# Kernel optimization log

Measured on AMD Instinct MI355X. Metric: run time of the kernel, lower is better.

## Reference

```python
import jax, jax.numpy as jnp
from jax import lax
import numpy as np

D_MODEL = 2048
BATCH = 4
SEQ = 4096
DEPTH = 4

PLE_DIM = 256
D_FF = 4 * D_MODEL
EPS = 1e-6
NEG = -1e30
FORCE_BONUS = 1e6

LRU_WIDTH = D_MODEL // 2
LRU_HEADS = 16
LRU_HEAD_DIM = LRU_WIDTH // LRU_HEADS
CONV_WIDTH = 4
LRU_C = 8.0
POOL_WIDTH = D_MODEL // 2
POOL_WINDOWS = (2, 4, 8, 16)
POOL_GROUPS = len(POOL_WINDOWS)
POOL_GROUP_DIM = POOL_WIDTH // POOL_GROUPS
AB_IN = 2 * LRU_WIDTH + POOL_WIDTH
AB_MIX = LRU_WIDTH + POOL_WIDTH

N_HEADS = 16
HEAD_DIM = D_MODEL // N_HEADS
N_KV = 4
HPG = N_HEADS // N_KV
KV_WIDTH = N_KV * HEAD_DIM
CMP_LEN = 32
CMP_STRIDE = 16
CMP_HIDDEN = 512
SEL_LEN = 64
SEL_TOPN = 16
WINDOW = 512
N_BRANCH = 3
Q_BLOCK = 32
C_MIX = N_HEADS * HEAD_DIM
C_IN = C_MIX + 6 * KV_WIDTH + N_BRANCH * N_HEADS

N_EVEN = (DEPTH + 1) // 2
N_ODD = DEPTH // 2


def rmsnorm(x, g):
    xf = x.astype(jnp.float32)
    y = xf * lax.rsqrt(jnp.mean(xf * xf, axis=-1, keepdims=True) + EPS)
    return (y * g.astype(jnp.float32)).astype(x.dtype)


def alibi_slopes():
    h = jnp.arange(1, N_HEADS + 1, dtype=jnp.float32)
    return jnp.exp2(-8.0 * h / N_HEADS).reshape(N_KV, HPG)


def causal_conv(x, w, b):
    S = x.shape[1]
    xp = jnp.pad(x, ((0, 0), (CONV_WIDTH - 1, 0), (0, 0)))
    out = b
    for k in range(CONV_WIDTH):
        out = out + xp[:, k:k + S] * w[k]
    return out


def _lin_combine(c1, c2):
    a1, b1 = c1
    a2, b2 = c2
    return a1 * a2, a2 * b1 + b2


def rg_lru(x, w_r, b_r, w_i, b_i, lam):
    B, S, W = x.shape
    xf = x.astype(jnp.float32)
    xh = xf.reshape(B, S, LRU_HEADS, LRU_HEAD_DIM)
    r = jax.nn.sigmoid(jnp.einsum('bshi,hij->bshj', xh, w_r.astype(jnp.float32)).reshape(B, S, W) + b_r.astype(jnp.float32))
    i = jax.nn.sigmoid(jnp.einsum('bshi,hij->bshj', xh, w_i.astype(jnp.float32)).reshape(B, S, W) + b_i.astype(jnp.float32))
    log_a = -LRU_C * r * jax.nn.softplus(-lam.astype(jnp.float32))
    a = jnp.exp(log_a)
    bvals = jnp.sqrt(-jnp.expm1(2.0 * log_a)) * (i * xf)
    _, h = lax.associative_scan(_lin_combine, (a, bvals), axis=1)
    return h.astype(x.dtype)


def pool_mixer(u, w, scale):
    B, S, _ = u.shape
    ug = u.astype(jnp.float32).reshape(B, S, POOL_GROUPS, POOL_GROUP_DIM)
    cs = jnp.cumsum(ug, axis=1)
    t = jnp.arange(S)
    outs = []
    for g, win in enumerate(POOL_WINDOWS):
        c = cs[:, :, g]
        prev = jnp.pad(c, ((0, 0), (win, 0), (0, 0)))[:, :S]
        cnt = jnp.minimum(t + 1, win).astype(jnp.float32)[None, :, None]
        outs.append((c - prev) / cnt - ug[:, :, g])
    d = jnp.stack(outs, axis=2)
    y = jnp.einsum('bsgi,gij->bsgj', d, w.astype(jnp.float32)).reshape(B, S, POOL_WIDTH)
    return (y * scale.astype(jnp.float32)).astype(u.dtype)


def ab_mixer(hn, w_in, conv_w, conv_b, w_r, b_r, w_i, b_i, lam, pool_w, pool_scale, w_out):
    z = hn @ w_in
    xr, gate, u = jnp.split(z, [LRU_WIDTH, 2 * LRU_WIDTH], axis=-1)
    xr = causal_conv(xr, conv_w, conv_b)
    y_lru = rg_lru(xr, w_r, b_r, w_i, b_i, lam) * jax.nn.gelu(gate)
    y_pool = pool_mixer(u, pool_w, pool_scale)
    return jnp.concatenate([y_lru, y_pool], axis=-1) @ w_out


def compress(kv, pos, w1, w2):
    S = kv.shape[1]
    n_cmp = (S - CMP_LEN) // CMP_STRIDE + 1
    idx = jnp.arange(n_cmp)[:, None] * CMP_STRIDE + jnp.arange(CMP_LEN)[None, :]
    blocks = kv[:, idx] + pos[None, None, :, None, :]
    hid = jax.nn.gelu(jnp.einsum('bnlgd,ldf->bngf', blocks, w1))
    return jnp.einsum('bngf,fd->bngd', hid, w2)


def nsa_mixer(hn, w_in, pos_k, w1_k, w2_k, pos_v, w1_v, w2_v, w_out):
    B, S, _ = hn.shape
    z = hn @ w_in
    splits = np.cumsum([C_MIX] + [KV_WIDTH] * 6).tolist()
    q, kc, vc, ks, vs, kw, vw, gl = jnp.split(z, splits, axis=-1)
    q = q.reshape(B, S, N_KV, HPG, HEAD_DIM) * (HEAD_DIM ** -0.5)
    kv_shape = (B, S, N_KV, HEAD_DIM)
    kc, vc, ks, vs, kw, vw = [a.reshape(kv_shape) for a in (kc, vc, ks, vs, kw, vw)]
    gates = jax.nn.sigmoid(gl.astype(jnp.float32)).reshape(B, S, N_BRANCH, N_KV, HPG)

    k_cmp = compress(kc, pos_k, w1_k, w2_k).astype(jnp.float32)
    v_cmp = compress(vc, pos_v, w1_v, w2_v).astype(jnp.float32)
    n_cmp = k_cmp.shape[1]
    n_sel = S // SEL_LEN
    top_n = min(SEL_TOPN, n_sel)
    cmp_start = jnp.arange(n_cmp) * CMP_STRIDE
    cmp_end = cmp_start + CMP_LEN - 1
    sel_start = jnp.arange(n_sel) * SEL_LEN
    ov = ((cmp_start[:, None] < sel_start[None, :] + SEL_LEN) & (cmp_start[:, None] + CMP_LEN > sel_start[None, :])).astype(jnp.float32)
    ks_blocks = ks.reshape(B, n_sel, SEL_LEN, N_KV, HEAD_DIM).transpose(0, 3, 1, 2, 4)
    vs_blocks = vs.reshape(B, n_sel, SEL_LEN, N_KV, HEAD_DIM).transpose(0, 3, 1, 2, 4)
    kw_pad = jnp.pad(kw, ((0, 0), (WINDOW, 0), (0, 0), (0, 0)))
    vw_pad = jnp.pad(vw, ((0, 0), (WINDOW, 0), (0, 0), (0, 0)))
    slopes = alibi_slopes()
    n_qblk = S // Q_BLOCK
    q_blocks = q.reshape(B, n_qblk, Q_BLOCK, N_KV, HPG, HEAD_DIM).swapaxes(0, 1)
    g_blocks = gates.reshape(B, n_qblk, Q_BLOCK, N_BRANCH, N_KV, HPG).swapaxes(0, 1)
    bi = jnp.arange(B)[:, None, None, None]
    gi = jnp.arange(N_KV)[None, :, None, None]
    jj = jnp.arange(n_sel)

    def one_block(args):
        blk, qb, gb = args
        t0 = blk * Q_BLOCK
        t = t0 + jnp.arange(Q_BLOCK)
        qf = qb.astype(jnp.float32)
        dist_c = (t[:, None] - cmp_end[None, :]).astype(jnp.float32)
        valid_c = dist_c >= 0
        s_c = jnp.einsum('bqghd,bngd->bghqn', qf, k_cmp) - slopes[None, :, :, None, None] * dist_c
        s_c = jnp.where(valid_c, s_c, NEG)
        p_c = jnp.where(valid_c, jax.nn.softmax(s_c, axis=-1), 0.0)
        o_c = jnp.einsum('bghqn,bngd->bqghd', p_c, v_cmp)
        imp = jnp.einsum('bghqn,nm->bgqm', p_c, ov)
        cur = t // SEL_LEN
        forced = (jj[None, :] == 0) | (jj[None, :] == cur[:, None]) | (jj[None, :] == cur[:, None] - 1)
        causal_s = sel_start[None, :] <= t[:, None]
        imp = jnp.where(forced, imp + FORCE_BONUS, imp)
        imp = jnp.where(causal_s, imp, NEG)
        _, idx = lax.top_k(imp, top_n)
        k_g = ks_blocks[bi, gi, idx].astype(jnp.float32)
        v_g = vs_blocks[bi, gi, idx].astype(jnp.float32)
        pos = idx[..., None] * SEL_LEN + jnp.arange(SEL_LEN)
        dist_s = (t[None, None, :, None, None] - pos).astype(jnp.float32)[:, :, None]
        s_s = jnp.einsum('bqghd,bgqnkd->bghqnk', qf, k_g) - slopes[None, :, :, None, None, None] * dist_s
        s_s = jnp.where(dist_s >= 0, s_s, NEG).reshape(B, N_KV, HPG, Q_BLOCK, top_n * SEL_LEN)
        p_s = jax.nn.softmax(s_s, axis=-1).reshape(B, N_KV, HPG, Q_BLOCK, top_n, SEL_LEN)
        o_s = jnp.einsum('bghqnk,bgqnkd->bqghd', p_s, v_g)
        kwb = lax.dynamic_slice_in_dim(kw_pad, t0, WINDOW + Q_BLOCK, axis=1).astype(jnp.float32)
        vwb = lax.dynamic_slice_in_dim(vw_pad, t0, WINDOW + Q_BLOCK, axis=1).astype(jnp.float32)
        s_pos = t0 - WINDOW + jnp.arange(WINDOW + Q_BLOCK)
        dist_w = t[:, None] - s_pos[None, :]
        valid_w = (dist_w >= 0) & (dist_w < WINDOW) & (s_pos[None, :] >= 0)
        s_w = jnp.einsum('bqghd,bkgd->bghqk', qf, kwb) - slopes[None, :, :, None, None] * dist_w.astype(jnp.float32)
        p_w = jax.nn.softmax(jnp.where(valid_w, s_w, NEG), axis=-1)
        o_w = jnp.einsum('bghqk,bkgd->bqghd', p_w, vwb)
        o = gb[:, :, 0, :, :, None] * o_c + gb[:, :, 1, :, :, None] * o_s + gb[:, :, 2, :, :, None] * o_w
        return o.astype(hn.dtype)

    o = lax.map(one_block, (jnp.arange(n_qblk), q_blocks, g_blocks))
    o = o.swapaxes(0, 1).reshape(B, S, C_MIX)
    return o @ w_out


def setup_inputs(seed: int = 0) -> dict:
    key = jax.random.key(seed)
    keys = iter(jax.random.split(key, 48))

    def nrm(shape, scale):
        return jax.random.normal(next(keys), shape, jnp.float32) * scale

    def gain(shape):
        return 1.0 + nrm(shape, 0.05)

    u = jax.random.uniform(next(keys), (N_EVEN, LRU_WIDTH), jnp.float32, 0.9, 0.999)
    s = u ** (1.0 / LRU_C)
    lam = jnp.log(s) - jnp.log1p(-s)
    return {
        'x': nrm((BATCH, SEQ, D_MODEL), 1.0),
        'p': nrm((DEPTH, BATCH, SEQ, PLE_DIM), 1.0),
        'ln_mix_g': gain((DEPTH, D_MODEL)),
        'ab_w_in': nrm((N_EVEN, D_MODEL, AB_IN), D_MODEL ** -0.5),
        'ab_conv_w': nrm((N_EVEN, CONV_WIDTH, LRU_WIDTH), CONV_WIDTH ** -0.5),
        'ab_conv_b': nrm((N_EVEN, LRU_WIDTH), 0.01),
        'ab_w_rgate': nrm((N_EVEN, LRU_HEADS, LRU_HEAD_DIM, LRU_HEAD_DIM), LRU_HEAD_DIM ** -0.5),
        'ab_b_rgate': nrm((N_EVEN, LRU_WIDTH), 0.1),
        'ab_w_igate': nrm((N_EVEN, LRU_HEADS, LRU_HEAD_DIM, LRU_HEAD_DIM), LRU_HEAD_DIM ** -0.5),
        'ab_b_igate': nrm((N_EVEN, LRU_WIDTH), 0.1),
        'ab_lambda': lam,
        'ab_pool_w': nrm((N_EVEN, POOL_GROUPS, POOL_GROUP_DIM, POOL_GROUP_DIM), POOL_GROUP_DIM ** -0.5),
        'ab_pool_scale': gain((N_EVEN, POOL_WIDTH)),
        'ab_w_out': nrm((N_EVEN, AB_MIX, D_MODEL), AB_MIX ** -0.5),
        'c_w_in': nrm((N_ODD, D_MODEL, C_IN), D_MODEL ** -0.5),
        'c_cmp_pos_k': nrm((N_ODD, CMP_LEN, HEAD_DIM), 0.02),
        'c_cmp_w1_k': nrm((N_ODD, CMP_LEN, HEAD_DIM, CMP_HIDDEN), (CMP_LEN * HEAD_DIM) ** -0.5),
        'c_cmp_w2_k': nrm((N_ODD, CMP_HIDDEN, HEAD_DIM), CMP_HIDDEN ** -0.5),
        'c_cmp_pos_v': nrm((N_ODD, CMP_LEN, HEAD_DIM), 0.02),
        'c_cmp_w1_v': nrm((N_ODD, CMP_LEN, HEAD_DIM, CMP_HIDDEN), (CMP_LEN * HEAD_DIM) ** -0.5),
        'c_cmp_w2_v': nrm((N_ODD, CMP_HIDDEN, HEAD_DIM), CMP_HIDDEN ** -0.5),
        'c_w_out': nrm((N_ODD, C_MIX, D_MODEL), C_MIX ** -0.5),
        'ln_mlp_g': gain((DEPTH, D_MODEL)),
        'mlp_w_up': nrm((DEPTH, D_MODEL, D_FF), D_MODEL ** -0.5),
# ... rest of the reference not shown
```

## Files before the change

kernel.hip:

```cpp
#include <hip/hip_runtime.h>
#include <hip/hip_cooperative_groups.h>
#include <cstdio>
namespace cg = cooperative_groups;

#ifndef REP_ATTN
#define REP_ATTN 1
#endif
#ifndef REP_LRU
#define REP_LRU 1
#endif
#ifndef REP_P0
#define REP_P0 1
#endif
#ifndef REP_UP
#define REP_UP 1
#endif
#ifndef MK_ONE_LAUNCH
#define MK_ONE_LAUNCH 1
#endif

#define LAS __attribute__((address_space(3)))
typedef unsigned short bf16_t;
typedef short bf16x8 __attribute__((ext_vector_type(8)));
typedef float f32x4 __attribute__((ext_vector_type(4)));
// ... 457 lines not shown
        const float* xr = X + (size_t)r * DM; f32x4 v[8]; float s = 0.f;
#pragma unroll
        for (int j = 0; j < 8; ++j) { v[j] = *(const f32x4*)(xr + (lane + 64 * j) * 4); s += (v[j][0] * v[j][0] + v[j][1] * v[j][1]) + (v[j][2] * v[j][2] + v[j][3] * v[j][3]); }
        s = wave_sum(s, lane); if (lane < 32) rss[(size_t)r * 32 + lane] = (lane == 0) ? s : 0.f;
#pragma unroll
        for (int j = 0; j < 8; ++j) { u32x2 w; w.x = pk2(v[j][0], v[j][1]); w.y = pk2(v[j][2], v[j][3]); *(u32x2*)(O + (size_t)r * DM + (lane + 64 * j) * 4) = w; }
    }
}
__device__ __forceinline__ void lru_item(LAS unsigned char* lds, int item, const bf16_t* ZE, const float* conv_w, const float* conv_b,
                                         const bf16_t* WrT, const bf16_t* WiT, const float* b_r, const float* b_i, const float* lam, bf16_t* YB) {
    const int tid = opaque_tid(), w = __builtin_amdgcn_readfirstlane(tid >> 6), lane = tid & 63, fr = lane & 15, fq = lane >> 4;
    const int b = item >> 6, hh = (item >> 2) & 15, qq = item & 3;
    LAS unsigned char* XC = lds;
    LAS float* SEGA = (LAS float*)(lds + 36864);
    LAS float* SEGB = SEGA + 1024;
    LAS float* HIN = SEGB + 1024;
    const int co = tid & 7, tr = tid >> 3;
    float cw[4][8], cb[8];
#pragma unroll
    for (int k = 0; k < 4; ++k)
#pragma unroll
        for (int e = 0; e < 8; ++e) cw[k][e] = conv_w[k * 1024 + hh * 64 + co * 8 + e];
#pragma unroll
    for (int e = 0; e < 8; ++e) cb[e] = conv_b[hh * 64 + co * 8 + e];
    bf16x8 wrf[2], wif[2];
#pragma unroll
    for (int kk = 0; kk < 2; ++kk) { wrf[kk] = *(const bf16x8*)(WrT + ((size_t)hh * 64 + qq * 16 + fr) * 64 + kk * 32 + fq * 8); wif[kk] = *(const bf16x8*)(WiT + ((size_t)hh * 64 + qq * 16 + fr) * 64 + kk * 32 + fq * 8); }
    const int ch = hh * 64 + qq * 16 + fr;
    const float br = b_r[ch], bi = b_i[ch];
    const float lm = lam[ch]; float sp8; { const float e = __expf(-lm); const float ser = e * (1.f - e * (0.5f - e * (0.33333333f - e * 0.25f)));
        sp8 = 8.0f * ((-lm > 20.f) ? -lm : (e < 0.03f ? ser : __logf(1.0f + e))); }
    float carry = 0.f;
    const bf16_t* zb = ZE + (size_t)b * SEQ * AB_IN;
    for (int sc = 0; sc < 16; ++sc) {
        const int t0 = sc * 256;
        {
            float xin[7][8];
#pragma unroll
            for (int r = 0; r < 7; ++r) { const int t = t0 + tr * 4 - 3 + r;
                if (t >= 0) { const u32x4 v = *(const u32x4*)(zb + (size_t)t * AB_IN + hh * 64 + co * 8);
                    xin[r][0] = bflo(v.x); xin[r][1] = bfhi(v.x); xin[r][2] = bflo(v.y); xin[r][3] = bfhi(v.y); xin[r][4] = bflo(v.z); xin[r][5] = bfhi(v.z); xin[r][6] = bflo(v.w); xin[r][7] = bfhi(v.w); }
                else {
#pragma unroll
                    for (int e = 0; e < 8; ++e) xin[r][e] = 0.f; } }
#pragma unroll
            for (int q = 0; q < 4; ++q) { float o[8];
#pragma unroll
                for (int e = 0; e < 8; ++e) o[e] = cb[e] + cw[0][e] * xin[q][e] + cw[1][e] * xin[q + 1][e] + cw[2][e] * xin[q + 2][e] + cw[3][e] * xin[q + 3][e];
                u32x4 wv; wv.x = pk2(o[0], o[1]); wv.y = pk2(o[2], o[3]); wv.z = pk2(o[4], o[5]); wv.w = pk2(o[6], o[7]);
                *(LAS u32x4*)(XC + (tr * 4 + q) * 144 + co * 16) = wv; }
        }
        __syncthreads();
        float av[2][4], bv[2][4];
#pragma unroll
        for (int ml = 0; ml < 2; ++ml) { const int mt = w * 2 + ml;
            f32x4 ar = (f32x4){0.f, 0.f, 0.f, 0.f}, ai = ar;
#pragma unroll
            for (int kk = 0; kk < 2; ++kk) { const bf16x8 xa = *(const LAS bf16x8*)(XC + (mt * 16 + fr) * 144 + kk * 64 + fq * 16);
                ar = __builtin_amdgcn_mfma_f32_16x16x32_bf16(xa, wrf[kk], ar, 0, 0, 0); ai = __builtin_amdgcn_mfma_f32_16x16x32_bf16(xa, wif[kk], ai, 0, 0, 0); }
            float A = 1.f, Bc = 0.f;
#pragma unroll
            for (int r = 0; r < 4; ++r) { const int tok = mt * 16 + fq * 4 + r;
                const float xcv = bf2f(*(const LAS unsigned short*)(XC + tok * 144 + (qq * 16 + fr) * 2));
                const float rg = sigmoidf_(ar[r] + br), ig = sigmoidf_(ai[r] + bi);
                const float la = -rg * sp8; const float a = __expf(la); const float x2 = 2.f * la; const float em = (x2 > -0.3f) ? -x2 * (1.f + x2 * 0.5f * (1.f + x2 * 0.33333333f * (1.f + x2 * 0.25f * (1.f + x2 * 0.2f * (1.f + x2 * 0.16666667f))))) : 1.f - __expf(x2);
                const float mult = sqrtf(fmaxf(em, 0.f));
                av[ml][r] = a; bv[ml][r] = mult * ig * xcv;
                Bc = a * Bc + bv[ml][r]; A = A * a; }
            const int sg = mt * 4 + fq; SEGA[sg * 16 + fr] = A; SEGB[sg * 16 + fr] = Bc; }
        __syncthreads();
        if (w == 0 && lane < 16) { float h = carry;
#pragma unroll 8
            for (int sg = 0; sg < 64; ++sg) { HIN[sg * 16 + lane] = h; h = SEGA[sg * 16 + lane] * h + SEGB[sg * 16 + lane]; }
            carry = h; }
        __syncthreads();
#pragma unroll
        for (int ml = 0; ml < 2; ++ml) { const int mt = w * 2 + ml; float h = HIN[(mt * 4 + fq) * 16 + fr];
#pragma unroll
            for (int r = 0; r < 4; ++r) { const int t = t0 + mt * 16 + fq * 4 + r; h = av[ml][r] * h + bv[ml][r];
                const float gt = bf2f(zb[(size_t)t * AB_IN + 1024 + ch]);
                YB[((size_t)b * SEQ + t) * DM + ch] = (bf16_t)f2bf(h * gelu_tanh(gt)); } }
    }
    __syncthreads();
}
__device__ __forceinline__ void pool_item(int item, const bf16_t* ZE, const float* scale, bf16_t* YB) {
    const int tid = opaque_tid(), b = item >> 6, tch = item & 63, co = tid & 127, seg = tid >> 7;
    const int win = 2 << (co >> 5);
    float sc[8];
#pragma unroll
    for (int e = 0; e < 8; ++e) sc[e] = scale[co * 8 + e];
    const bf16_t* zb = ZE + (size_t)b * SEQ * AB_IN + 2048 + co * 8;
    const int ts = tch * 64 + seg * 16;
    float sum[8];
#pragma unroll
    for (int e = 0; e < 8; ++e) sum[e] = 0.f;
    for (int s = ts - win + 1; s < ts; ++s) if (s >= 0) { const u32x4 v = *(const u32x4*)(zb + (size_t)s * AB_IN);
        sum[0] += bflo(v.x); sum[1] += bfhi(v.x); sum[2] += bflo(v.y); sum[3] += bfhi(v.y); sum[4] += bflo(v.z); sum[5] += bfhi(v.z); sum[6] += bflo(v.w); sum[7] += bfhi(v.w); }
    for (int t = ts; t < ts + 16; ++t) {
        const u32x4 v = *(const u32x4*)(zb + (size_t)t * AB_IN);
        float x[8] = {bflo(v.x), bfhi(v.x), bflo(v.y), bfhi(v.y), bflo(v.z), bfhi(v.z), bflo(v.w), bfhi(v.w)};
        const float inv = 1.0f / (float)((t + 1) < win ? (t + 1) : win);
        float o[8];
#pragma unroll
        for (int e = 0; e < 8; ++e) { sum[e] += x[e]; o[e] = (sum[e] * inv - x[e]) * sc[e]; }
        u32x4 wv; wv.x = pk2(o[0], o[1]); wv.y = pk2(o[2], o[3]); wv.z = pk2(o[4], o[5]); wv.w = pk2(o[6], o[7]);
        *(u32x4*)(YB + ((size_t)b * SEQ + t) * DM + 1024 + co * 8) = wv;
        const int so = t - win + 1;
        if (so >= 0) { const u32x4 q = *(const u32x4*)(zb + (size_t)so * AB_IN);
            sum[0] -= bflo(q.x); sum[1] -= bfhi(q.x); sum[2] -= bflo(q.y); sum[3] -= bfhi(q.y); sum[4] -= bflo(q.z); sum[5] -= bfhi(q.z); sum[6] -= bflo(q.w); sum[7] -= bfhi(q.w); }
    }
}

constexpr int KT_PITCH = 272, VT_PITCH = 144;
constexpr int AL_KT = 0, AL_VT = 64 * KT_PITCH, AL_IMPA = 36864, AL_IMPB = AL_IMPA + 64 * 65 * 4, AL_SEL = AL_IMPB + 64 * 65 * 4, AL_UNI = AL_SEL + 512, AL_Q = 73728, Q_WAVE = 32 * KT_PITCH;
constexpr float QSCALE2 = 0.08838834764831845f * LOG2E;
constexpr float NEGB = -1e30f;

struct StageRegs { u32x4 k[2], v[2]; };
__device__ __forceinline__ void stage_load(StageRegs& R, const bf16_t* kbase, const bf16_t* vbase, int vpitch, int tid) {
    const int kr = tid >> 3, kc = tid & 7, vr = tid >> 2, vc = tid & 3;
    R.k[0] = *(const u32x4*)(kbase + kr * 128 + kc * 8); R.k[1] = *(const u32x4*)(kbase + kr * 128 + 64 + kc * 8);
    R.v[0] = *(const u32x4*)(vbase + (size_t)vr * vpitch + vc * 8); R.v[1] = *(const u32x4*)(vbase + (size_t)vr * vpitch + 32 + vc * 8);
}
__device__ __forceinline__ void stage_store(const StageRegs& R, LAS unsigned char* lds, int tid) {
    const int kr = tid >> 3, kc = tid & 7, vr = tid >> 2, vc = tid & 3;
    *(LAS u32x4*)(lds + AL_KT + kr * KT_PITCH + kc * 16) = R.k[0]; *(LAS u32x4*)(lds + AL_KT + kr * KT_PITCH + 128 + kc * 16) = R.k[1];
    *(LAS u32x4*)(lds + AL_VT + vr * VT_PITCH + vc * 16) = R.v[0]; *(LAS u32x4*)(lds + AL_VT + vr * VT_PITCH + 64 + vc * 16) = R.v[1];
}
template <int MODE>
__device__ __forceinline__ void attn_tile(bool MASK, LAS unsigned char* lds, f32x4 (&O)[2][8], float (&m)[2], float (&l)[2], const int (&tpos)[2], float slope2,
                                          int kp0, const bool (&selbit)[2], int fr, int fq, int wv, int tile64, int lane) {
    constexpr int KS = (MODE <= 1) ? 16 : 1;
    f32x4 s[2][4];
#pragma unroll
    for (int ci = 0; ci < 2; ++ci)
#pragma unroll
        for (int k4 = 0; k4 < 4; ++k4) s[ci][k4] = (f32x4){0.f, 0.f, 0.f, 0.f};
#pragma unroll
    for (int kk = 0; kk < 4; ++kk) {
        const bf16x8 q0 = *(const LAS bf16x8*)(lds + AL_Q + wv * Q_WAVE + fr * KT_PITCH + kk * 64 + fq * 16);
        const bf16x8 q1 = *(const LAS bf16x8*)(lds + AL_Q + wv * Q_WAVE + (16 + fr) * KT_PITCH + kk * 64 + fq * 16);
#pragma unroll
        for (int k4 = 0; k4 < 4; ++k4) { const bf16x8 kf = *(const LAS bf16x8*)(lds + AL_KT + (k4 * 16 + fr) * KT_PITCH + kk * 64 + fq * 16);
            s[0][k4] = __builtin_amdgcn_mfma_f32_16x16x32_bf16(kf, q0, s[0][k4], 0, 0, 0);
            s[1][k4] = __builtin_amdgcn_mfma_f32_16x16x32_bf16(kf, q1, s[1][k4], 0, 0, 0); } }
    const float sk = slope2 * (float)KS;
    float alpha[2] = {1.f, 1.f};
#pragma unroll
    for (int ci = 0; ci < 2; ++ci) {
        const int base = tpos[ci] - kp0 - KS * (fq * 4);
        const float bb = -slope2 * (float)base;
        float mx = NEGB;
#pragma unroll
        for (int k4 = 0; k4 < 4; ++k4)
#pragma unroll
            for (int j = 0; j < 4; ++j) {
                s[ci][k4][j] = __builtin_fmaf(s[ci][k4][j], QSCALE2, __builtin_fmaf(sk, (float)(k4 * 16 + j), bb)); }
        if (MASK) {
#pragma unroll
            for (int k4 = 0; k4 < 4; ++k4)
#pragma unroll
                for (int j = 0; j < 4; ++j) { const int c = KS * (k4 * 16 + j); bool ok = c <= base; if (MODE == 3) ok = ok && (base - c < 512); s[ci][k4][j] = ok ? s[ci][k4][j] : 2.0f * NEGB; } }
#pragma unroll
        for (int k4 = 0; k4 < 4; ++k4)
#pragma unroll
            for (int j = 0; j < 4; ++j) mx = fmaxf(mx, s[ci][k4][j]);
        if (MODE == 2) mx = selbit[ci] ? mx : NEGB;
        if (MODE != 1) {
            mx = fmaxf(mx, shx(mx, lane, 16)); mx = fmaxf(mx, shx(mx, lane, 32));
            const float mn = fmaxf(m[ci], mx); alpha[ci] = __builtin_amdgcn_exp2f(m[ci] - mn); m[ci] = mn;
            float ps = 0.f;
#pragma unroll
            for (int k4 = 0; k4 < 4; ++k4)
#pragma unroll
                for (int j = 0; j < 4; ++j) { const float p = __builtin_amdgcn_exp2f(s[ci][k4][j] - mn); s[ci][k4][j] = p; ps += p; }
            if (MODE == 2) ps = selbit[ci] ? ps : 0.f;
            l[ci] = l[ci] * alpha[ci] + ps;
        } else {
#pragma unroll
            for (int k4 = 0; k4 < 4; ++k4) {
#pragma unroll
                for (int j = 0; j < 4; ++j) s[ci][k4][j] = __builtin_amdgcn_exp2f(s[ci][k4][j] - m[ci]) * l[ci];
                float a = (s[ci][k4][0] + s[ci][k4][1]) + (s[ci][k4][2] + s[ci][k4][3]); float b3 = s[ci][k4][3];
                a += shx(a, lane, 1); a += shx(a, lane, 2); b3 += shx(b3, lane, 1); b3 += shx(b3, lane, 2);
                if ((fr & 3) == 0) { const int tl = wv * 8 + ci * 4 + (fr >> 2); const int ms = tile64 * 16 + k4 * 4 + fq;
                    ((LAS float*)(lds + AL_IMPA))[tl * 65 + ms] = a; ((LAS float*)(lds + AL_IMPB))[tl * 65 + ms + 1] = b3; } }
        }
    }
    if (MODE >= 2) {
        if (__builtin_amdgcn_ballot_w64(alpha[0] != 1.f || alpha[1] != 1.f) != 0ull) {
#pragma unroll
            for (int ci = 0; ci < 2; ++ci)
#pragma unroll
                for (int dt = 0; dt < 8; ++dt) O[ci][dt] = O[ci][dt] * alpha[ci]; }
    }
    if (MODE != 0) {
#pragma unroll
        for (int ks = 0; ks < 2; ++ks) {
            bf16x8 pf[2];
#pragma unroll
            for (int ci = 0; ci < 2; ++ci) { u32x4 w; w.x = pk2(s[ci][2 * ks][0], s[ci][2 * ks][1]); w.y = pk2(s[ci][2 * ks][2], s[ci][2 * ks][3]); w.z = pk2(s[ci][2 * ks + 1][0], s[ci][2 * ks + 1][1]); w.w = pk2(s[ci][2 * ks + 1][2], s[ci][2 * ks + 1][3]);
                if (MODE == 2) { w.x = selbit[ci] ? w.x : 0u; w.y = selbit[ci] ? w.y : 0u; w.z = selbit[ci] ? w.z : 0u; w.w = selbit[ci] ? w.w : 0u; }
                pf[ci] = __builtin_bit_cast(bf16x8, w); }
#pragma unroll
            for (int dt = 0; dt < 8; ++dt) { const LAS unsigned char* vp = lds + AL_VT + (dt * 16 + fr) * VT_PITCH + (ks * 32 + fq * 4) * 2;
                const u32x2 lo = *(const LAS u32x2*)vp, hi = *(const LAS u32x2*)(vp + 32);
                const bf16x8 vf = __builtin_bit_cast(bf16x8, (u32x4){lo.x, lo.y, hi.x, hi.y});
                O[0][dt] = __builtin_amdgcn_mfma_f32_16x16x32_bf16(vf, pf[0], O[0][dt], 0, 0, 0);
                O[1][dt] = __builtin_amdgcn_mfma_f32_16x16x32_bf16(vf, pf[1], O[1][dt], 0, 0, 0); }
        }
    }
}

__device__ __forceinline__ void nsa_item(LAS unsigned char* lds, int b, int g, int tq, const bf16_t* Q, const bf16_t* KS, const bf16_t* VST, const bf16_t* KW, const bf16_t* VWT,
                                         const bf16_t* KCMP, const bf16_t* VCMPT, const float* GL, bf16_t* YB) {
    const int tid = opaque_tid(), wv = __builtin_amdgcn_readfirstlane(tid >> 6), lane = tid & 63, fr = lane & 15, fq = lane >> 4;
    const int t0 = tq * 64, bg = b * 4 + g, head = g * 4 + (fr & 3);
    LAS float* IMPA = (LAS float*)(lds + AL_IMPA);
    LAS unsigned long long* SEL = (LAS unsigned long long*)(lds + AL_SEL);
    LAS unsigned long long* UNI = (LAS unsigned long long*)(lds + AL_UNI);
    __syncthreads();
    for (int i = tid; i < 2 * 64 * 65; i += 512) IMPA[i] = 0.f;
    int tpos[2];
#pragma unroll
    for (int ci = 0; ci < 2; ++ci) { tpos[ci] = t0 + wv * 8 + ci * 4 + (fr >> 2);
        const bf16_t* qp = Q + ((size_t)(b * SEQ + tpos[ci])) * DM + head * 128 + fq * 8;
#pragma unroll
        for (int kk = 0; kk < 4; ++kk) *(LAS bf16x8*)(lds + AL_Q + wv * Q_WAVE + (ci * 16 + fr) * KT_PITCH + kk * 64 + fq * 16) = *(const bf16x8*)(qp + kk * 32);
    }
    const float slope2 = exp2f(-0.5f * (float)(head + 1)) * LOG2E;
    f32x4 O[2][8]; float m[2], l[2]; bool selbit[2] = {true, true};
#pragma unroll
    for (int ci = 0; ci < 2; ++ci)
#pragma unroll
        for (int dt = 0; dt < 8; ++dt) { O[ci][dt] = (f32x4){0.f, 0.f, 0.f, 0.f}; }
    StageRegs R;
    const int ncmp = ((t0 + 32) >> 4) + 1, nct = (ncmp + 63) >> 6;
    const bf16_t* kcb = KCMP + (size_t)bg * 256 * 128; const bf16_t* vcb = VCMPT + (size_t)bg * 128 * 256;
    m[0] = m[1] = NEGB; l[0] = l[1] = 0.f;
    stage_load(R, kcb, vcb, 256, tid);
    for (int ct = 0; ct < nct; ++ct) {
        __syncthreads(); stage_store(R, lds, tid); __syncthreads();
        if (ct + 1 < nct) stage_load(R, kcb + (size_t)(ct + 1) * 64 * 128, vcb + (ct + 1) * 64, 256, tid);
        attn_tile<0>(1024 * ct + 1039 > t0, lds, O, m, l, tpos, slope2, 16 * (ct * 64) + 31, selbit, fr, fq, wv, ct, lane);
    }
#pragma unroll
    for (int ci = 0; ci < 2; ++ci) { float lt = l[ci]; lt += shx(lt, lane, 16); lt += shx(lt, lane, 32); l[ci] = lt > 0.f ? 1.0f / lt : 0.f; }
    stage_load(R, kcb, vcb, 256, tid);
    for (int ct = 0; ct < nct; ++ct) {
        __syncthreads(); stage_store(R, lds, tid); __syncthreads();
        if (ct + 1 < nct) stage_load(R, kcb + (size_t)(ct + 1) * 64 * 128, vcb + (ct + 1) * 64, 256, tid);
        attn_tile<1>(1024 * ct + 1039 > t0, lds, O, m, l, tpos, slope2, 16 * (ct * 64) + 31, selbit, fr, fq, wv, ct, lane);
    }
#pragma unroll
    for (int ci = 0; ci < 2; ++ci) { const float gc = GL[((size_t)(b * SEQ + tpos[ci])) * 48 + head];
        bf16_t* op = YB + ((size_t)(b * SEQ + tpos[ci])) * DM + head * 128 + fq * 4;
#pragma unroll
        for (int dt = 0; dt < 8; ++dt) { const f32x4 o = O[ci][dt] * gc; u32x2 w; w.x = pk2(o[0], o[1]); w.y = pk2(o[2], o[3]); *(u32x2*)(op + dt * 16) = w; O[ci][dt] = (f32x4){0.f, 0.f, 0.f, 0.f}; } }
    __syncthreads();
    {
        const int cur = tq; unsigned long long wun = 0ull;
#pragma unroll 1
        for (int tk = 0; tk < 8; ++tk) { const int tl = wv * 8 + tk;
            float v = IMPA[tl * 65 + lane] + IMPA[64 * 65 + tl * 65 + lane];
            if (lane == 0 || lane == cur || lane == cur - 1) v += 1e6f;
            if (lane > cur) v = NEGB;
            int rank = 0; const int vi = __builtin_bit_cast(int, v);
#pragma unroll
            for (int mm = 0; mm < 64; ++mm) { const float vm = __builtin_bit_cast(float, __builtin_amdgcn_readlane(vi, mm)); rank += ((vm > v) || (vm == v && mm < lane)) ? 1 : 0; }
            const unsigned long long mk = __ballot(rank < 16 && lane <= cur);
            wun |= mk;
            if (lane == 0) SEL[tl] = mk; }
        if (lane == 0) UNI[wv] = wun;
    }
    __syncthreads();
    unsigned long long selm[2], wun, bun = 0ull;
#pragma unroll
    for (int ci = 0; ci < 2; ++ci) selm[ci] = SEL[wv * 8 + ci * 4 + (fr >> 2)];
    wun = UNI[wv];
#pragma unroll
    for (int i = 0; i < 8; ++i) bun |= UNI[i];
    { const unsigned lo = __builtin_amdgcn_readfirstlane((unsigned)bun), hi = __builtin_amdgcn_readfirstlane((unsigned)(bun >> 32)); bun = ((unsigned long long)hi << 32) | lo;
      const unsigned lo2 = __builtin_amdgcn_readfirstlane((unsigned)wun), hi2 = __builtin_amdgcn_readfirstlane((unsigned)(wun >> 32)); wun = ((unsigned long long)hi2 << 32) | lo2; }
    const bf16_t* ksb = KS + (size_t)bg * SEQ * 128; const bf16_t* vsb = VST + (size_t)bg * 128 * SEQ;
    m[0] = m[1] = NEGB; l[0] = l[1] = 0.f;
    {
        unsigned long long rem = bun; int j = 63 - __builtin_clzll(rem); rem &= ~(1ull << j);
        stage_load(R, ksb + (size_t)j * 64 * 128, vsb + j * 64, SEQ, tid);
        for (;;) {
            __syncthreads(); stage_store(R, lds, tid); __syncthreads();
            const int jn = rem ? 63 - __builtin_clzll(rem) : -1; if (jn >= 0) { rem &= ~(1ull << jn); stage_load(R, ksb + (size_t)jn * 64 * 128, vsb + jn * 64, SEQ, tid); }
            if ((wun >> j) & 1ull) { selbit[0] = (selm[0] >> j) & 1ull; selbit[1] = (selm[1] >> j) & 1ull;
                attn_tile<2>(j == tq, lds, O, m, l, tpos, slope2, j * 64, selbit, fr, fq, wv, 0, lane); }
            if (jn < 0) break; j = jn;
        }
    }
#pragma unroll
    for (int ci = 0; ci < 2; ++ci) { float lt = l[ci]; lt += shx(lt, lane, 16); lt += shx(lt, lane, 32); const float gs = GL[((size_t)(b * SEQ + tpos[ci])) * 48 + 16 + head]; const float sc = lt > 0.f ? gs / lt : 0.f;
        bf16_t* op = YB + ((size_t)(b * SEQ + tpos[ci])) * DM + head * 128 + fq * 4;
#pragma unroll
        for (int dt = 0; dt < 8; ++dt) { const f32x4 o = O[ci][dt] * sc; const u32x2 pv = *(const u32x2*)(op + dt * 16); u32x2 w; w.x = pk2(bflo(pv.x) + o[0], bfhi(pv.x) + o[1]); w.y = pk2(bflo(pv.y) + o[2], bfhi(pv.y) + o[3]); *(u32x2*)(op + dt * 16) = w; O[ci][dt] = (f32x4){0.f, 0.f, 0.f, 0.f}; } }
    const bf16_t* kwb = KW + (size_t)bg * SEQ * 128; const bf16_t* vwb = VWT + (size_t)bg * 128 * SEQ;
    m[0] = m[1] = NEGB; l[0] = l[1] = 0.f; selbit[0] = selbit[1] = true;
    {
        const int j0 = tq >= 8 ? tq - 8 : 0;
        stage_load(R, kwb + (size_t)tq * 64 * 128, vwb + tq * 64, SEQ, tid);
        for (int j = tq; j >= j0; --j) {
            __syncthreads(); stage_store(R, lds, tid); __syncthreads();
            if (j > j0) stage_load(R, kwb + (size_t)(j - 1) * 64 * 128, vwb + (j - 1) * 64, SEQ, tid);
            attn_tile<3>(j == tq || j == tq - 8, lds, O, m, l, tpos, slope2, j * 64, selbit, fr, fq, wv, 0, lane);
        }
    }
#pragma unroll
    for (int ci = 0; ci < 2; ++ci) { float lt = l[ci]; lt += shx(lt, lane, 16); lt += shx(lt, lane, 32); const float gwv = GL[((size_t)(b * SEQ + tpos[ci])) * 48 + 32 + head]; const float sc = lt > 0.f ? gwv / lt : 0.f;
        bf16_t* op = YB + ((size_t)(b * SEQ + tpos[ci])) * DM + head * 128 + fq * 4;
#pragma unroll
        for (int dt = 0; dt < 8; ++dt) { const f32x4 o = O[ci][dt] * sc; const u32x2 pv = *(const u32x2*)(op + dt * 16); u32x2 w; w.x = pk2(bflo(pv.x) + o[0], bfhi(pv.x) + o[1]); w.y = pk2(bflo(pv.y) + o[2], bfhi(pv.y) + o[3]); *(u32x2*)(op + dt * 16) = w; } }
}

__global__ void __launch_bounds__(512) fwd_kernel(Args a) {
    extern __shared__ __attribute__((aligned(16))) unsigned char lds_raw[];
    LAS unsigned char* lds = (LAS unsigned char*)lds_raw;
    const int G = gridDim.x, bx = blockIdx.x;
    const int NGW = G * 8, NGT = G * 512;
#define GW() (opq(bx) * 8 + __builtin_amdgcn_readfirstlane(opaque_tid() >> 6))
    unsigned char* ws = a.ws;
    int ph = 0;
    { volatile LAS unsigned* MISC = (volatile LAS unsigned*)(lds + LDS_BYTES - 64); if (threadIdx.x < 16) MISC[threadIdx.x] = 0u; }
    __syncthreads();
    (void)xcd_barrier_post((unsigned*)(ws + WS_BAR), (volatile LAS unsigned*)(lds + LDS_BYTES - 64));
#ifndef ONLY
#define ONLY -1
#endif
#define EN(id) (ONLY < 0 || ONLY == (id))
#define ON() (ph >= a.lo && ph < a.hi)
#define SEAM() do { ++ph; if (a.one) { if (ph == 1) cg::this_grid().sync(); else { XcdBarrier bar; bar.bar = (unsigned*)(opqp(ws) + WS_BAR); bar.x = xb_xcc_id(); bar.st = (volatile LAS unsigned*)(lds + LDS_BYTES - 64); xcd_barrier(bar); } } } while (0)

    bf16_t* XN = (bf16_t*)(ws + WS_XN); bf16_t* YB = (bf16_t*)(ws + WS_YB); unsigned char* Z = ws + WS_Z;
    float* posb = (float*)(ws + WS_POSB);

    if (EN(0) && ON())
#pragma unroll 1
    for (int rp0 = 0; rp0 < REP_P0; ++rp0) {
// ... 55 lines not shown
        unsigned char* wsl = opqp(ws); unsigned char* Zl = wsl + WS_Z; bf16_t* XNl = (bf16_t*)(wsl + WS_XN); bf16_t* YBl = (bf16_t*)(wsl + WS_YB); float* posbl = (float*)(wsl + WS_POSB);
        const float* hin = (layer == 0) ? a.in[0] : a.out;
        float* RSS = (float*)(wsl + WS_ROWSS); float* PPl = (float*)(wsl + WS_PP);
        const bf16_t* Ain = (layer == 0) ? XNl : YBl;
        if (EN(3) && ON()) {
            if (even) { pg8::Gemm gm{Ain, (const bf16_t*)(wsl + WS_WIN + j * SZ_WIN), T_TOK, AB_IN, DM, DM, DM};
                pg8::StaticOrder S; S.init(T_TOK, AB_IN, opq(G), opq(bx)); EpiBf16<0> E{(bf16_t*)Zl, AB_IN, nullptr, RSS + (size_t)(layer * 3) * T_TOK * 32}; pg8::gemm_phase(lds, gm, S, E); }
            else { pg8::Gemm gm{Ain, (const bf16_t*)(wsl + WS_CIN + j * SZ_CIN), T_TOK, C_INP, DM, DM, DM};
                pg8::StaticOrder S; S.init(T_TOK, C_INP, opq(G), opq(bx));
                EpiNsa E{(bf16_t*)(Zl + Z_Q), (bf16_t*)(Zl + Z_KC), (bf16_t*)(Zl + Z_VC), (bf16_t*)(Zl + Z_KS), (bf16_t*)(Zl + Z_VST), (bf16_t*)(Zl + Z_KW), (bf16_t*)(Zl + Z_VWT), (float*)(Zl + Z_GL), RSS + (size_t)(layer * 3) * T_TOK * 32};
                pg8::gemm_phase(lds, gm, S, E); }
        }
        SEAM();
        if (even) {
            if (EN(4) && ON()) {
#ifndef NO_LRU
#pragma unroll 1
                for (int rp = 0; rp < REP_LRU; ++rp)
                for (int it = opq(bx); it < 256; it += G)
                    lru_item(lds, it, (const bf16_t*)Zl, a.in[4] + (size_t)j * 4096, a.in[5] + j * 1024, (const bf16_t*)(wsl + WS_WR + j * SZ_WRI), (const bf16_t*)(wsl + WS_WI + j * SZ_WRI),
                             a.in[7] + j * 1024, a.in[9] + j * 1024, a.in[10] + j * 1024, YBl);
#endif
                for (int it = opq(bx); it < 256; it += G) pool_item(it, (const bf16_t*)Zl, a.in[12] + j * 1024, YBl);
            }
            SEAM();
        } else {
            if (EN(5) && ON()) {
                if (bx < 64) { const int kv = bx >> 5;
                    pg8::Gemm gm{(const bf16_t*)(Zl + (kv ? Z_VC : Z_KC)), (const bf16_t*)(wsl + (kv ? WS_W1V : WS_W1K) + j * SZ_W1), 4096, 512, 4096, 2048, 4096};
                    pg8::StaticOrder S; S.init(4096, 512, opq(G), opq(bx) & 31);
                    EpiBf16<2> E{(bf16_t*)(Zl + (kv ? Z_HIDV : Z_HIDK)), 512, posbl + (j * 2 + kv) * 512, nullptr}; pg8::gemm_phase(lds, gm, S, E); }
                else if (bx < 128) { pg8::Gemm gm{Ain, (const bf16_t*)(wsl + WS_WGL + (size_t)j * 256 * DM * 2), T_TOK, 256, DM, DM, DM};
                    pg8::StaticOrder S; S.init(T_TOK, 256, opq(G), opq(bx) - 64); EpiGates E{(float*)(Zl + Z_GL), RSS + (size_t)(layer * 3) * T_TOK * 32}; pg8::gemm_phase(lds, gm, S, E); }
            }
            SEAM();
            if (EN(6) && ON()) {
                if (bx < 16) { pg8::Gemm gm{(const bf16_t*)(Zl + Z_HIDK), (const bf16_t*)(wsl + WS_W2K + j * SZ_W2), 4096, 256, 512, 512, 512};
                    pg8::StaticOrder S; S.init(4096, 256, opq(G), opq(bx)); EpiCmp2<0> E{(bf16_t*)(Zl + Z_KCMP)}; pg8::gemm_phase(lds, gm, S, E); }
                else if (bx < 32) { pg8::Gemm gm{(const bf16_t*)(Zl + Z_HIDV), (const bf16_t*)(wsl + WS_W2V + j * SZ_W2), 4096, 256, 512, 512, 512};
                    pg8::StaticOrder S; S.init(4096, 256, opq(G), opq(bx) - 16); EpiCmp2<1> E{(bf16_t*)(Zl + Z_VCMPT)}; pg8::gemm_phase(lds, gm, S, E); }
            }
            SEAM();
            if (EN(7) && ON()) {
#pragma unroll 1
                for (int rp = 0; rp < REP_ATTN; ++rp)
                for (int it = opq(bx), r = 0; it < 1024; it += G, ++r) { const int c = it % 256, rr = it / 256; const int cp = (rr & 1) ? 255 - c : c;
                    const int tq = 63 - (rr * 16 + (cp >> 4)), bgi = cp & 15;
#ifndef NO_ATTN
                    nsa_item(lds, bgi >> 2, bgi & 3, tq, (const bf16_t*)(Zl + Z_Q), (const bf16_t*)(Zl + Z_KS), (const bf16_t*)(Zl + Z_VST), (const bf16_t*)(Zl + Z_KW), (const bf16_t*)(Zl + Z_VWT),
                             (const bf16_t*)(Zl + Z_KCMP), (const bf16_t*)(Zl + Z_VCMPT), (const float*)(Zl + Z_GL), YBl);
#endif
                }
                __syncthreads();
            }
            SEAM();
        }
        if (EN(8) && ON()) { pg8::Gemm gm{YBl, (const bf16_t*)(wsl + (even ? WS_WOUT : WS_COUT) + j * SZ_SQ), T_TOK, DM, DM, DM, DM};
            pg8::StaticOrder S; S.init(T_TOK, DM, opq(G), opq(bx)); EpiF32<0> E{hin, a.out, nullptr, DM, XNl, RSS + (size_t)(layer * 3 + 1) * T_TOK * 32, nullptr}; pg8::gemm_phase(lds, gm, S, E);
            { pg8::Gemm gp{(const bf16_t*)(wsl + WS_PB) + (size_t)layer * T_TOK * PLE, (const bf16_t*)(wsl + WS_WP + layer * SZ_WP), T_TOK, DM, PLE, PLE, PLE};
              pg8::StaticOrder S2; S2.init(T_TOK, DM, opq(G), opq(bx)); EpiF32<2> E2{nullptr, PPl, nullptr, DM, nullptr, nullptr, nullptr}; pg8::gemm_phase(lds, gp, S2, E2); } }
        SEAM();
        if (EN(10) && ON())
#pragma unroll 1
        for (int rpu = 0; rpu < REP_UP; ++rpu) { pg8::Gemm gm{XNl, (const bf16_t*)(wsl + WS_WUP + layer * SZ_UP), T_TOK, DFF, DM, DM, DM};
            pg8::StaticOrder S; S.init(T_TOK, DFF, opq(G), opq(bx)); EpiBf16<1> E{(bf16_t*)Zl, DFF, nullptr, RSS + (size_t)(layer * 3 + 1) * T_TOK * 32}; pg8::gemm_phase(lds, gm, S, E); }
        SEAM();
        if (EN(11) && ON()) { pg8::Gemm gm{(const bf16_t*)Zl, (const bf16_t*)(wsl + WS_WDN + layer * SZ_UP), T_TOK, DM, DFF, DFF, DFF};
            pg8::StaticOrder S; S.init(T_TOK, DM, opq(G), opq(bx)); EpiF32<0> E{a.out, a.out, nullptr, DM, XNl, RSS + (size_t)(layer * 3 + 2) * T_TOK * 32, nullptr}; pg8::gemm_phase(lds, gm, S, E); }
        SEAM();
        if (EN(13) && ON()) { pg8::Gemm gm{XNl, (const bf16_t*)(wsl + WS_WG + layer * SZ_SQ), T_TOK, DM, DM, DM, DM};
            pg8::StaticOrder S; S.init(T_TOK, DM, opq(G), opq(bx)); EpiF32<1> E{a.out, a.out, PPl, DM, YBl, RSS + (size_t)(layer * 3 + 3) * T_TOK * 32, RSS + (size_t)(layer * 3 + 2) * T_TOK * 32}; pg8::gemm_phase(lds, gm, S, E); }
        SEAM();
    }
    if (EN(14) && ON()) rmsnorm_rows<true>(a.out, a.in[28], nullptr, a.out, bx, NGW);
#undef ON
#undef SEAM
}
constexpr int N_PHASES = 1 + 2 * 9 + 2 * 11 + 1;

extern "C" void kernel_launch(void* const* d_in, const int* in_sizes, int n_in, void* d_out, int out_size, void* d_ws, size_t ws_size, hipStream_t stream) {
    static int grid = 0;
    if (grid == 0) {
        if (n_in != 29 || ws_size < WS_END) { fprintf(stderr, "kernel_launch: unexpected n_in %d / ws %zu (need %zu)\n", n_in, ws_size, (size_t)WS_END); grid = -1; return; }
        int dev = 0, cus = 0, per_cu = 0;
        hipGetDevice(&dev); hipDeviceGetAttribute(&cus, hipDeviceAttributeMultiprocessorCount, dev);
        if (hipFuncSetAttribute((const void*)fwd_kernel, hipFuncAttributeMaxDynamicSharedMemorySize, LDS_BYTES) != hipSuccess) { fprintf(stderr, "hipFuncSetAttribute failed\n"); grid = -1; return; }
        if (hipOccupancyMaxActiveBlocksPerMultiprocessor(&per_cu, (const void*)fwd_kernel, 512, LDS_BYTES) != hipSuccess || per_cu < 1) { fprintf(stderr, "occupancy query: %d\n", per_cu); per_cu = 1; }
        (void)hipGetLastError();
        grid = cus;
    }
    if (grid < 0) return;
    Args a{};
// ... 14 lines not shown
```

Baseline: 8.768 ms.

## Double-buffer attention KV tiles, keep Q in registers, prefetch LRU inputs, move PLE GEMM

The attention item now alternates between two LDS KV buffers, which removes one block barrier per tile, and holds the Q fragments in registers instead of LDS. The RG-LRU item prefetches the next chunk's conv inputs and gate values into registers ahead of use. On odd layers the PLE projection GEMM now runs on otherwise idle blocks during the compression/gates phase instead of after the output projection. This costs more registers and LDS and may lower occupancy. The second KV buffer's placement relative to the IMP/Q regions is also a correctness risk.

```diff
diff --git a/kernel.hip b/kernel.hip
--- a/kernel.hip
+++ b/kernel.hip
@@ -513,23 +513,30 @@
         sp8 = 8.0f * ((-lm > 20.f) ? -lm : (e < 0.03f ? ser : __logf(1.0f + e))); }
     float carry = 0.f;
     const bf16_t* zb = ZE + (size_t)b * SEQ * AB_IN;
+    u32x4 xr[7];
+#pragma unroll
+    for (int r = 0; r < 7; ++r) { const int t = tr * 4 - 3 + r; xr[r] = (t >= 0) ? *(const u32x4*)(zb + (size_t)t * AB_IN + hh * 64 + co * 8) : (u32x4){0u, 0u, 0u, 0u}; }
     for (int sc = 0; sc < 16; ++sc) {
         const int t0 = sc * 256;
+        unsigned short gr[2][4];
+#pragma unroll
+        for (int ml = 0; ml < 2; ++ml)
+#pragma unroll
+            for (int r = 0; r < 4; ++r) gr[ml][r] = zb[(size_t)(t0 + (w * 2 + ml) * 16 + fq * 4 + r) * AB_IN + 1024 + ch];
         {
             float xin[7][8];
 #pragma unroll
-            for (int r = 0; r < 7; ++r) { const int t = t0 + tr * 4 - 3 + r;
-                if (t >= 0) { const u32x4 v = *(const u32x4*)(zb + (size_t)t * AB_IN + hh * 64 + co * 8);
-                    xin[r][0] = bflo(v.x); xin[r][1] = bfhi(v.x); xin[r][2] = bflo(v.y); xin[r][3] = bfhi(v.y); xin[r][4] = bflo(v.z); xin[r][5] = bfhi(v.z); xin[r][6] = bflo(v.w); xin[r][7] = bfhi(v.w); }
-                else {
-#pragma unroll
-                    for (int e = 0; e < 8; ++e) xin[r][e] = 0.f; } }
+            for (int r = 0; r < 7; ++r) { const u32x4 v = xr[r];
+                xin[r][0] = bflo(v.x); xin[r][1] = bfhi(v.x); xin[r][2] = bflo(v.y); xin[r][3] = bfhi(v.y); xin[r][4] = bflo(v.z); xin[r][5] = bfhi(v.z); xin[r][6] = bflo(v.w); xin[r][7] = bfhi(v.w); }
 #pragma unroll
             for (int q = 0; q < 4; ++q) { float o[8];
 #pragma unroll
                 for (int e = 0; e < 8; ++e) o[e] = cb[e] + cw[0][e] * xin[q][e] + cw[1][e] * xin[q + 1][e] + cw[2][e] * xin[q + 2][e] + cw[3][e] * xin[q + 3][e];
                 u32x4 wv; wv.x = pk2(o[0], o[1]); wv.y = pk2(o[2], o[3]); wv.z = pk2(o[4], o[5]); wv.w = pk2(o[6], o[7]);
                 *(LAS u32x4*)(XC + (tr * 4 + q) * 144 + co * 16) = wv; }
+            if (sc < 15) {
+#pragma unroll
+                for (int r = 0; r < 7; ++r) xr[r] = *(const u32x4*)(zb + (size_t)(t0 + 256 + tr * 4 - 3 + r) * AB_IN + hh * 64 + co * 8); }
         }
         __syncthreads();
         float av[2][4], bv[2][4];
@@ -559,7 +566,7 @@
         for (int ml = 0; ml < 2; ++ml) { const int mt = w * 2 + ml; float h = HIN[(mt * 4 + fq) * 16 + fr];
 #pragma unroll
             for (int r = 0; r < 4; ++r) { const int t = t0 + mt * 16 + fq * 4 + r; h = av[ml][r] * h + bv[ml][r];
-                const float gt = bf2f(zb[(size_t)t * AB_IN + 1024 + ch]);
+                const float gt = bf2f(gr[ml][r]);
                 YB[((size_t)b * SEQ + t) * DM + ch] = (bf16_t)f2bf(h * gelu_tanh(gt)); } }
     }
     __syncthreads();
@@ -593,7 +600,7 @@
 }
 
 constexpr int KT_PITCH = 272, VT_PITCH = 144;
-constexpr int AL_KT = 0, AL_VT = 64 * KT_PITCH, AL_IMPA = 36864, AL_IMPB = AL_IMPA + 64 * 65 * 4, AL_SEL = AL_IMPB + 64 * 65 * 4, AL_UNI = AL_SEL + 512, AL_Q = 73728, Q_WAVE = 32 * KT_PITCH;
+constexpr int AL_KT = 0, AL_VT = 64 * KT_PITCH, AL_BUF = 36864  , AL_IMPA = 2 * 36864, AL_IMPB = AL_IMPA + 64 * 65 * 4, AL_SEL = AL_IMPB + 64 * 65 * 4, AL_UNI = AL_SEL + 512, AL_Q = 73728, Q_WAVE = 32 * KT_PITCH;
 constexpr float QSCALE2 = 0.08838834764831845f * LOG2E;
 constexpr float NEGB = -1e30f;
 
@@ -609,7 +616,7 @@
     *(LAS u32x4*)(lds + AL_VT + vr * VT_PITCH + vc * 16) = R.v[0]; *(LAS u32x4*)(lds + AL_VT + vr * VT_PITCH + 64 + vc * 16) = R.v[1];
 }
 template <int MODE>
-__device__ __forceinline__ void attn_tile(bool MASK, LAS unsigned char* lds, f32x4 (&O)[2][8], float (&m)[2], float (&l)[2], const int (&tpos)[2], float slope2,
+__device__ __forceinline__ void attn_tile(bool MASK, LAS unsigned char* lds, LAS unsigned char* ldsi, const bf16x8 (&qf)[2][4], f32x4 (&O)[2][8], float (&m)[2], float (&l)[2], const int (&tpos)[2], float slope2,
                                           int kp0, const bool (&selbit)[2], int fr, int fq, int wv, int tile64, int lane) {
     constexpr int KS = (MODE <= 1) ? 16 : 1;
     f32x4 s[2][4];
@@ -619,8 +626,7 @@
         for (int k4 = 0; k4 < 4; ++k4) s[ci][k4] = (f32x4){0.f, 0.f, 0.f, 0.f};
 #pragma unroll
     for (int kk = 0; kk < 4; ++kk) {
-        const bf16x8 q0 = *(const LAS bf16x8*)(lds + AL_Q + wv * Q_WAVE + fr * KT_PITCH + kk * 64 + fq * 16);
-        const bf16x8 q1 = *(const LAS bf16x8*)(lds + AL_Q + wv * Q_WAVE + (16 + fr) * KT_PITCH + kk * 64 + fq * 16);
+        const bf16x8 q0 = qf[0][kk], q1 = qf[1][kk];
 #pragma unroll
         for (int k4 = 0; k4 < 4; ++k4) { const bf16x8 kf = *(const LAS bf16x8*)(lds + AL_KT + (k4 * 16 + fr) * KT_PITCH + kk * 64 + fq * 16);
             s[0][k4] = __builtin_amdgcn_mfma_f32_16x16x32_bf16(kf, q0, s[0][k4], 0, 0, 0);
@@ -665,7 +671,7 @@
                 float a = (s[ci][k4][0] + s[ci][k4][1]) + (s[ci][k4][2] + s[ci][k4][3]); float b3 = s[ci][k4][3];
                 a += shx(a, lane, 1); a += shx(a, lane, 2); b3 += shx(b3, lane, 1); b3 += shx(b3, lane, 2);
                 if ((fr & 3) == 0) { const int tl = wv * 8 + ci * 4 + (fr >> 2); const int ms = tile64 * 16 + k4 * 4 + fq;
-                    ((LAS float*)(lds + AL_IMPA))[tl * 65 + ms] = a; ((LAS float*)(lds + AL_IMPB))[tl * 65 + ms + 1] = b3; } }
+                    ((LAS float*)(ldsi + AL_IMPA))[tl * 65 + ms] = a; ((LAS float*)(ldsi + AL_IMPB))[tl * 65 + ms + 1] = b3; } }
         }
     }
     if (MODE >= 2) {
@@ -702,12 +708,12 @@
     LAS unsigned long long* UNI = (LAS unsigned long long*)(lds + AL_UNI);
     __syncthreads();
     for (int i = tid; i < 2 * 64 * 65; i += 512) IMPA[i] = 0.f;
-    int tpos[2];
+    int tpos[2]; bf16x8 qf[2][4]; int tc = 0;
 #pragma unroll
     for (int ci = 0; ci < 2; ++ci) { tpos[ci] = t0 + wv * 8 + ci * 4 + (fr >> 2);
         const bf16_t* qp = Q + ((size_t)(b * SEQ + tpos[ci])) * DM + head * 128 + fq * 8;
 #pragma unroll
-        for (int kk = 0; kk < 4; ++kk) *(LAS bf16x8*)(lds + AL_Q + wv * Q_WAVE + (ci * 16 + fr) * KT_PITCH + kk * 64 + fq * 16) = *(const bf16x8*)(qp + kk * 32);
+        for (int kk = 0; kk < 4; ++kk) qf[ci][kk] = *(const bf16x8*)(qp + kk * 32);
     }
     const float slope2 = exp2f(-0.5f * (float)(head + 1)) * LOG2E;
     f32x4 O[2][8]; float m[2], l[2]; bool selbit[2] = {true, true};
@@ -721,17 +727,17 @@
     m[0] = m[1] = NEGB; l[0] = l[1] = 0.f;
     stage_load(R, kcb, vcb, 256, tid);
     for (int ct = 0; ct < nct; ++ct) {
-        __syncthreads(); stage_store(R, lds, tid); __syncthreads();
+        LAS unsigned char* kvb = lds + (tc & 1) * AL_BUF; ++tc; stage_store(R, kvb, tid); __syncthreads();
         if (ct + 1 < nct) stage_load(R, kcb + (size_t)(ct + 1) * 64 * 128, vcb + (ct + 1) * 64, 256, tid);
-        attn_tile<0>(1024 * ct + 1039 > t0, lds, O, m, l, tpos, slope2, 16 * (ct * 64) + 31, selbit, fr, fq, wv, ct, lane);
+        attn_tile<0>(1024 * ct + 1039 > t0, kvb, lds, qf, O, m, l, tpos, slope2, 16 * (ct * 64) + 31, selbit, fr, fq, wv, ct, lane);
     }
 #pragma unroll
     for (int ci = 0; ci < 2; ++ci) { float lt = l[ci]; lt += shx(lt, lane, 16); lt += shx(lt, lane, 32); l[ci] = lt > 0.f ? 1.0f / lt : 0.f; }
     stage_load(R, kcb, vcb, 256, tid);
     for (int ct = 0; ct < nct; ++ct) {
-        __syncthreads(); stage_store(R, lds, tid); __syncthreads();
+        LAS unsigned char* kvb = lds + (tc & 1) * AL_BUF; ++tc; stage_store(R, kvb, tid); __syncthreads();
         if (ct + 1 < nct) stage_load(R, kcb + (size_t)(ct + 1) * 64 * 128, vcb + (ct + 1) * 64, 256, tid);
-        attn_tile<1>(1024 * ct + 1039 > t0, lds, O, m, l, tpos, slope2, 16 * (ct * 64) + 31, selbit, fr, fq, wv, ct, lane);
+        attn_tile<1>(1024 * ct + 1039 > t0, kvb, lds, qf, O, m, l, tpos, slope2, 16 * (ct * 64) + 31, selbit, fr, fq, wv, ct, lane);
     }
 #pragma unroll
     for (int ci = 0; ci < 2; ++ci) { const float gc = GL[((size_t)(b * SEQ + tpos[ci])) * 48 + head];
@@ -769,10 +775,10 @@
         unsigned long long rem = bun; int j = 63 - __builtin_clzll(rem); rem &= ~(1ull << j);
         stage_load(R, ksb + (size_t)j * 64 * 128, vsb + j * 64, SEQ, tid);
         for (;;) {
-            __syncthreads(); stage_store(R, lds, tid); __syncthreads();
+            LAS unsigned char* kvb = lds + (tc & 1) * AL_BUF; ++tc; stage_store(R, kvb, tid); __syncthreads();
             const int jn = rem ? 63 - __builtin_clzll(rem) : -1; if (jn >= 0) { rem &= ~(1ull << jn); stage_load(R, ksb + (size_t)jn * 64 * 128, vsb + jn * 64, SEQ, tid); }
             if ((wun >> j) & 1ull) { selbit[0] = (selm[0] >> j) & 1ull; selbit[1] = (selm[1] >> j) & 1ull;
-                attn_tile<2>(j == tq, lds, O, m, l, tpos, slope2, j * 64, selbit, fr, fq, wv, 0, lane); }
+                attn_tile<2>(j == tq, kvb, lds, qf, O, m, l, tpos, slope2, j * 64, selbit, fr, fq, wv, 0, lane); }
             if (jn < 0) break; j = jn;
         }
     }
@@ -787,9 +793,9 @@
         const int j0 = tq >= 8 ? tq - 8 : 0;
         stage_load(R, kwb + (size_t)tq * 64 * 128, vwb + tq * 64, SEQ, tid);
         for (int j = tq; j >= j0; --j) {
-            __syncthreads(); stage_store(R, lds, tid); __syncthreads();
+            LAS unsigned char* kvb = lds + (tc & 1) * AL_BUF; ++tc; stage_store(R, kvb, tid); __syncthreads();
             if (j > j0) stage_load(R, kwb + (size_t)(j - 1) * 64 * 128, vwb + (j - 1) * 64, SEQ, tid);
-            attn_tile<3>(j == tq || j == tq - 8, lds, O, m, l, tpos, slope2, j * 64, selbit, fr, fq, wv, 0, lane);
+            attn_tile<3>(j == tq || j == tq - 8, kvb, lds, qf, O, m, l, tpos, slope2, j * 64, selbit, fr, fq, wv, 0, lane);
         }
     }
 #pragma unroll
@@ -911,6 +917,8 @@
                     EpiBf16<2> E{(bf16_t*)(Zl + (kv ? Z_HIDV : Z_HIDK)), 512, posbl + (j * 2 + kv) * 512, nullptr}; pg8::gemm_phase(lds, gm, S, E); }
                 else if (bx < 128) { pg8::Gemm gm{Ain, (const bf16_t*)(wsl + WS_WGL + (size_t)j * 256 * DM * 2), T_TOK, 256, DM, DM, DM};
                     pg8::StaticOrder S; S.init(T_TOK, 256, opq(G), opq(bx) - 64); EpiGates E{(float*)(Zl + Z_GL), RSS + (size_t)(layer * 3) * T_TOK * 32}; pg8::gemm_phase(lds, gm, S, E); }
+                else { pg8::Gemm gp{(const bf16_t*)(wsl + WS_PB) + (size_t)layer * T_TOK * PLE, (const bf16_t*)(wsl + WS_WP + layer * SZ_WP), T_TOK, DM, PLE, PLE, PLE};
+                    pg8::StaticOrder S2; S2.init(T_TOK, DM, 128, opq(bx) - 128); EpiF32<2> E2{nullptr, PPl, nullptr, DM, nullptr, nullptr, nullptr}; pg8::gemm_phase(lds, gp, S2, E2); }
             }
             SEAM();
             if (EN(6) && ON()) {
@@ -936,7 +944,7 @@
         }
         if (EN(8) && ON()) { pg8::Gemm gm{YBl, (const bf16_t*)(wsl + (even ? WS_WOUT : WS_COUT) + j * SZ_SQ), T_TOK, DM, DM, DM, DM};
             pg8::StaticOrder S; S.init(T_TOK, DM, opq(G), opq(bx)); EpiF32<0> E{hin, a.out, nullptr, DM, XNl, RSS + (size_t)(layer * 3 + 1) * T_TOK * 32, nullptr}; pg8::gemm_phase(lds, gm, S, E);
-            { pg8::Gemm gp{(const bf16_t*)(wsl + WS_PB) + (size_t)layer * T_TOK * PLE, (const bf16_t*)(wsl + WS_WP + layer * SZ_WP), T_TOK, DM, PLE, PLE, PLE};
+            if (even) { pg8::Gemm gp{(const bf16_t*)(wsl + WS_PB) + (size_t)layer * T_TOK * PLE, (const bf16_t*)(wsl + WS_WP + layer * SZ_WP), T_TOK, DM, PLE, PLE, PLE};
               pg8::StaticOrder S2; S2.init(T_TOK, DM, opq(G), opq(bx)); EpiF32<2> E2{nullptr, PPl, nullptr, DM, nullptr, nullptr, nullptr}; pg8::gemm_phase(lds, gp, S2, E2); } }
         SEAM();
         if (EN(10) && ON())
```

Result: faster. 8.579 ms (-2.2%).
